# Optimization experiments

Hardware: AMD Instinct MI355X
Metric: run time of the kernel (lower is better)

## Reference

```python
"""Hybrid streaming-encoder layer: parallel head groups (MLA + RWKV-7) inside a macaron pair of half-step SwiGLU FFNs, adaLN-conditioned.

Inputs:
  x          (BATCH, SEQ, D_MODEL) float32 residual stream
  c          (BATCH, D_MODEL) float32 per-sequence conditioning vector
  positions  (BATCH, SEQ) int32 absolute stream positions (rotary)
  plus per-layer parameters stacked on a leading DEPTH axis.
Output: (BATCH, SEQ, D_MODEL).
"""
import jax, jax.numpy as jnp
from jax import lax

D_MODEL = 1024
BATCH = 8
SEQ = 8192
DEPTH = 1

CHUNK = 64
Q_BLOCK = 128
D_MIX = D_MODEL
MLA_HEADS = 4
MLA_NOPE = 128
MLA_ROPE = 64
MLA_V = 128
MLA_WIDTH = MLA_HEADS * MLA_V
Q_LORA = 384
KV_LORA = 256
ROPE_BASE = 10000.0
RWKV_HEAD = 64
RWKV_WIDTH = D_MIX - MLA_WIDTH
RWKV_HEADS = RWKV_WIDTH // RWKV_HEAD
DECAY_LORA = 64
AAA_LORA = 64
GATE_LORA = 128
MLA_COLS = Q_LORA + KV_LORA + MLA_ROPE
RWKV_COLS = 3 * RWKV_WIDTH + DECAY_LORA + AAA_LORA + GATE_LORA
IN_COLS = MLA_COLS + RWKV_COLS
D_FF = 2816
NORM_EPS = 1e-6
GN_EPS = 64e-5
N_MOD = 9


def rmsnorm(x, g, eps=NORM_EPS):
    x32 = x.astype(jnp.float32)
    y = x32 * lax.rsqrt(jnp.mean(x32 * x32, axis=-1, keepdims=True) + eps)
    return (y * g.astype(jnp.float32)).astype(x.dtype)


def modulate(u, shift, scale):
    return u * (1.0 + scale[:, None, :]) + shift[:, None, :]


def swiglu(u, w_gate, w_up, w_down):
    return (jax.nn.silu(u @ w_gate) * (u @ w_up)) @ w_down


def apply_rot(x, cos, sin):
    half = x.shape[-1] // 2
    x32 = x.astype(jnp.float32)
    x1, x2 = x32[..., :half], x32[..., half:]
    return jnp.concatenate([x1 * cos - x2 * sin, x2 * cos + x1 * sin], axis=-1).astype(x.dtype)


def mla_group(p_q, p_kv, p_kr, cos, sin, q_norm_g, w_uq, kv_norm_g, w_ukv):
    """Multi-head latent attention, block-causal over chunks. Returns (B, S, MLA_WIDTH)."""
    B, S, _ = p_q.shape
    q = (rmsnorm(p_q, q_norm_g) @ w_uq).reshape(B, S, MLA_HEADS, MLA_NOPE + MLA_ROPE)
    q_nope = q[..., :MLA_NOPE]
    q_rope = apply_rot(q[..., MLA_NOPE:], cos[:, :, None, :], sin[:, :, None, :])
    kv = (rmsnorm(p_kv, kv_norm_g) @ w_ukv).reshape(B, S, MLA_HEADS, MLA_NOPE + MLA_V)
    k_nope, v = kv[..., :MLA_NOPE], kv[..., MLA_NOPE:]
    k_rope = apply_rot(p_kr, cos, sin)
    nb = S // Q_BLOCK
    qn_b = q_nope.reshape(B, nb, Q_BLOCK, MLA_HEADS, MLA_NOPE).transpose(1, 0, 2, 3, 4)
    qr_b = q_rope.reshape(B, nb, Q_BLOCK, MLA_HEADS, MLA_ROPE).transpose(1, 0, 2, 3, 4)
    key_chunk = jnp.arange(S) // CHUNK
    scale = (MLA_NOPE + MLA_ROPE) ** -0.5

    def block(args):
        qn, qr, i = args
        s = (jnp.einsum('bqhd,bkhd->bhqk', qn, k_nope)
             + jnp.einsum('bqhd,bkd->bhqk', qr, k_rope)).astype(jnp.float32) * scale
        q_chunk = (i * Q_BLOCK + jnp.arange(Q_BLOCK)) // CHUNK
        mask = key_chunk[None, :] <= q_chunk[:, None]
        s = jnp.where(mask[None, None], s, -jnp.inf)
        pr = jax.nn.softmax(s, axis=-1).astype(v.dtype)
        return jnp.einsum('bhqk,bkhd->bqhd', pr, v)

    o = lax.map(block, (qn_b, qr_b, jnp.arange(nb)))
    return o.transpose(1, 0, 2, 3, 4).reshape(B, S, MLA_WIDTH)


def rwkv7_group(p, shift_mix, w0, w2, a0, a2, g2, k_k, k_a, r_k, ln_w, ln_b):
    """RWKV-7 time mixing on its projected columns. Returns (B, S, RWKV_WIDTH)."""
    B, S, _ = p.shape
    C, H, N = RWKV_WIDTH, RWKV_HEADS, RWKV_HEAD
    f32 = jnp.float32
    p_prev = jnp.pad(p, ((0, 0), (1, 0), (0, 0)))[:, :-1]
    p = p + (p_prev - p) * shift_mix
    r, k, v = p[..., :C], p[..., C:2 * C], p[..., 2 * C:3 * C]
    o = 3 * C
    xw = p[..., o:o + DECAY_LORA]
    xa = p[..., o + DECAY_LORA:o + DECAY_LORA + AAA_LORA]
    xg = p[..., o + DECAY_LORA + AAA_LORA:]
    w_log = -jax.nn.softplus(-(w0 + jnp.tanh(xw) @ w2)) - 0.5
    decay = jnp.exp(-jnp.exp(w_log.astype(f32)))
    a = jax.nn.sigmoid(a0 + xa @ a2)
    g = jax.nn.sigmoid(xg) @ g2
    kk = (k * k_k).astype(f32).reshape(B, S, H, N)
    kk = kk / jnp.maximum(jnp.sqrt(jnp.sum(kk * kk, axis=-1, keepdims=True)), 1e-12)
    k = k * (1.0 + (a - 1.0) * k_a)
    heads = lambda t: t.astype(f32).reshape(B, S, H, N)
    r_h, k_h, v_h, a_h = heads(r), heads(k), heads(v), heads(a)
    tm = lambda t: jnp.moveaxis(t.reshape(B, S, H, N), 1, 0)

    def step(state, inp):
        r_t, w_t, k_t, v_t, aa_t, bb_t = inp
        sa = jnp.einsum('bhvk,bhk->bhv', state, aa_t)
        state = (state * w_t[:, :, None, :] + sa[..., None] * bb_t[:, :, None, :]
                 + v_t[..., None] * k_t[:, :, None, :])
        return state, jnp.einsum('bhvk,bhk->bhv', state, r_t)

    s0 = jnp.zeros((B, H, N, N), f32)
    _, y = lax.scan(step, s0, (tm(r_h), tm(decay), tm(k_h), tm(v_h), tm(-kk), tm(kk * a_h)))
    y = jnp.moveaxis(y, 0, 1)
    mu = jnp.mean(y, axis=-1, keepdims=True)
    var = jnp.mean(jnp.square(y - mu), axis=-1, keepdims=True)
    y = ((y - mu) * lax.rsqrt(var + GN_EPS)).reshape(B, S, C) * ln_w.astype(f32) + ln_b.astype(f32)
    bonus = jnp.sum(r_h * k_h * r_k.astype(f32), axis=-1, keepdims=True) * v_h
    out = (y + bonus.reshape(B, S, C)) * g.astype(f32)
    return out.astype(p.dtype)


def setup_inputs(seed: int = 0) -> dict:
    key = jax.random.key(seed)
    ks = iter(jax.random.split(key, 48))
    L, D, C = DEPTH, D_MODEL, RWKV_WIDTH

    def nrm(shape, scale):
        return scale * jax.random.normal(next(ks), shape, jnp.float32)

    def gain(shape):
        return 1.0 + nrm(shape, 0.02)

    def unif(shape, lo, hi):
        return jax.random.uniform(next(ks), shape, jnp.float32, lo, hi)

    x = nrm((BATCH, SEQ, D), 1.0)
    c = nrm((BATCH, D), 1.0)
    offset = jax.random.randint(next(ks), (BATCH, 1), 0, 4096, dtype=jnp.int32)
    positions = offset + jnp.arange(SEQ, dtype=jnp.int32)[None, :]
    return {
        "x": x,
        "c": c,
        "positions": positions,
        "w_mod": nrm((L, D, N_MOD * D), 0.5 * D ** -0.5),
        "b_mod": nrm((L, N_MOD * D), 0.02),
        "ffn1_norm_g": gain((L, D)),
        "ffn1_w_gate": nrm((L, D, D_FF), D ** -0.5),
        "ffn1_w_up": nrm((L, D, D_FF), D ** -0.5),
        "ffn1_w_down": nrm((L, D_FF, D), D_FF ** -0.5),
        "mix_norm_g": gain((L, D)),
        "w_in": nrm((L, D, IN_COLS), D ** -0.5),
        "q_norm_g": gain((L, Q_LORA)),
        "w_uq": nrm((L, Q_LORA, MLA_HEADS * (MLA_NOPE + MLA_ROPE)), Q_LORA ** -0.5),
        "kv_norm_g": gain((L, KV_LORA)),
        "w_ukv": nrm((L, KV_LORA, MLA_HEADS * (MLA_NOPE + MLA_V)), KV_LORA ** -0.5),
        "attn_out_norm_g": gain((L, MLA_WIDTH)),
        "rwkv_shift_mix": unif((L, RWKV_COLS), 0.0, 1.0),
        "rwkv_w0": unif((L, C), -5.5, 0.5),
        "rwkv_w2": nrm((L, DECAY_LORA, C), 0.1 * DECAY_LORA ** -0.5),
        "rwkv_a0": nrm((L, C), 0.1),
        "rwkv_a2": nrm((L, AAA_LORA, C), 0.5 * AAA_LORA ** -0.5),
        "rwkv_g2": nrm((L, GATE_LORA, C), GATE_LORA ** -0.5),
        "rwkv_k_k": 0.85 + nrm((L, C), 0.05),
        "rwkv_k_a": 1.0 + nrm((L, C), 0.05),
        "rwkv_r_k": nrm((L, RWKV_HEADS, RWKV_HEAD), 0.1),
        "rwkv_ln_w": gain((L, C)),
        "rwkv_ln_b": nrm((L, C), 0.02),
        "w_out": nrm((L, D_MIX, D), D_MIX ** -0.5),
        "ffn2_norm_g": gain((L, D)),
        "ffn2_w_gate": nrm((L, D, D_FF), D ** -0.5),
        "ffn2_w_up": nrm((L, D, D_FF), D ** -0.5),
        "ffn2_w_down": nrm((L, D_FF, D), D_FF ** -0.5),
        "final_norm_g": gain((D,)),
    }


def reference(x, c, positions, w_mod, b_mod, ffn1_norm_g, ffn1_w_gate, ffn1_w_up, ffn1_w_down,
              mix_norm_g, w_in, q_norm_g, w_uq, kv_norm_g, w_ukv, attn_out_norm_g,
              rwkv_shift_mix, rwkv_w0, rwkv_w2, rwkv_a0, rwkv_a2, rwkv_g2, rwkv_k_k, rwkv_k_a,
              rwkv_r_k, rwkv_ln_w, rwkv_ln_b, w_out, ffn2_norm_g, ffn2_w_gate, ffn2_w_up,
              ffn2_w_down, final_norm_g):
    half = MLA_ROPE // 2
    inv_freq = ROPE_BASE ** (-jnp.arange(half, dtype=jnp.float32) / half)
    ang = positions.astype(jnp.float32)[..., None] * inv_freq
    cos, sin = jnp.cos(ang), jnp.sin(ang)
    c_act = jax.nn.silu(c)
    h = x
    for l in range(DEPTH):
        mod = c_act @ w_mod[l] + b_mod[l]
        sh1, sc1, gt1, sh2, sc2, gt2, sh3, sc3, gt3 = jnp.split(mod, N_MOD, axis=-1)
        u = modulate(rmsnorm(h, ffn1_norm_g[l]), sh1, sc1)
        h = h + 0.5 * gt1[:, None, :] * swiglu(u, ffn1_w_gate[l], ffn1_w_up[l], ffn1_w_down[l])
        u = modulate(rmsnorm(h, mix_norm_g[l]), sh2, sc2)
        proj = u @ w_in[l]
        p_q = proj[..., :Q_LORA]
        p_kv = proj[..., Q_LORA:Q_LORA + KV_LORA]
        p_kr = proj[..., Q_LORA + KV_LORA:MLA_COLS]
        p_rw = proj[..., MLA_COLS:]
        y_a = mla_group(p_q, p_kv, p_kr, cos, sin, q_norm_g[l], w_uq[l], kv_norm_g[l], w_ukv[l])
        y_a = rmsnorm(y_a, attn_out_norm_g[l])
        y_b = rwkv7_group(p_rw, rwkv_shift_mix[l], rwkv_w0[l], rwkv_w2[l], rwkv_a0[l], rwkv_a2[l],
                          rwkv_g2[l], rwkv_k_k[l], rwkv_k_a[l], rwkv_r_k[l], rwkv_ln_w[l], rwkv_ln_b[l])
        y = jnp.concatenate([y_a, y_b], axis=-1) @ w_out[l]
        h = h + gt2[:, None, :] * y
        u = modulate(rmsnorm(h, ffn2_norm_g[l]), sh3, sc3)
        h = h + 0.5 * gt3[:, None, :] * swiglu(u, ffn2_w_gate[l], ffn2_w_up[l], ffn2_w_down[l])
    return rmsnorm(h, final_norm_g)
```

## Files before the change

kernel.hip:

```cpp
#include <hip/hip_runtime.h>
#include <hip/hip_cooperative_groups.h>
#include <cstdio>
#include <cstdint>
namespace cg = cooperative_groups;
namespace pg8 {
#define PG8_LAS __attribute__((address_space(3)))
typedef unsigned short bf16_t;
typedef short bf16x8 __attribute__((ext_vector_type(8)));
typedef float f32x4 __attribute__((ext_vector_type(4)));
typedef unsigned u32x4 __attribute__((ext_vector_type(4)));
constexpr int BM = 256, BK = 64, HALF = 128, HTB = HALF * BK * 2  , STAGE_BYTES = 8 * HTB, NXCD = 8, WGM = 8;

__host__ __device__ __forceinline__ int lds_byte(int r, int c) { const int st = (r >> 4) * 2 + (c >> 5), rr = r & 15, cc = c & 31, ob = rr * 64 + cc * 2; return st * 1024 + (ob ^ (((ob >> 9) & 1) << 5)); }
__host__ __device__ __forceinline__ void stage_rc(int b, int& R, int& C) { const int st = b / 1024, sb = b % 1024, swz = sb ^ (((sb >> 9) & 1) << 5); R = (st >> 1) * 16 + swz / 64; C = (st & 1) * 32 + (swz % 64) / 2; }
__host__ __device__ __forceinline__ int perm32(int rho) { const int n = rho >> 4, i = rho & 15; return 8 * (i >> 2) + 4 * n + (i & 3); }

struct Unit { int pm, pn; };
struct Gemm { const bf16_t* A; const bf16_t* Bt; int M, N, K; };

struct StaticOrder {
    int nM, nN, nwg, G, c;
    __host__ __device__ void init(int M, int N, int G_, int c_) { nM = M / BM; nN = N / BM; nwg = nM * nN; G = G_; c = c_; }
    __host__ __device__ bool next(int i, Unit& u) const {
        const long L = (long)i * G + c; if (L >= nwg) return false;
// ... 439 lines not shown
          KR[(size_t)row * 64 + 8 * (ri >> 2) + (ri & 3)] = (bf16)(o & 0xffffu); KR[(size_t)row * 64 + 8 * (ri >> 2) + 4 + (ri & 3)] = (bf16)(o >> 16); } }
    { const f32x4 mx = *(const f32x4*)(mix + 4 * lane);
      float cu[4] = {bf2f(m.lc.x & 0xffffu), bf2f(m.lc.x >> 16), bf2f(m.lc.y & 0xffffu), bf2f(m.lc.y >> 16)}; const float pv[4] = {bf2f(m.lp.x & 0xffffu), bf2f(m.lp.x >> 16), bf2f(m.lp.y & 0xffffu), bf2f(m.lp.y >> 16)};
#pragma unroll
      for (int e = 0; e < 4; ++e) { float p = cu[e] + (pv[e] - cu[e]) * mx[e];
          if (lane < 16) p = 1.f - 2.f / (1.f + __expf(2.f * p)); else if (lane >= 32) p = 1.f / (1.f + __expf(-p));
          cu[e] = p; }
      u32x2 w; w.x = pk2(cu[0], cu[1]); w.y = pk2(cu[2], cu[3]); *(u32x2*)(LIN + (size_t)row * 256 + 4 * lane) = w; }
}
__device__ __forceinline__ void phase_mixprep(const Args& a, int lane, int gw, int NGW, int rowEnd = MT) {
    unsigned char* ws = a.ws;
    const bf16* PM = (const bf16*)(ws + WS_PMLA); const bf16* PR = (const bf16*)(ws + WS_PRW); const int* pos = (const int*)a.in[2];
    const float invf = powf(10000.0f, -(float)(lane & 31) / 32.0f);
#pragma unroll 1
    for (int row = gw; row < rowEnd; row += 2 * NGW) { const int row2 = row + NGW; const bool has2 = row2 < rowEnd;
        MixIn A, B; mixprep_load(A, PM, PR, pos, row, lane); mixprep_load(B, PM, PR, pos, has2 ? row2 : row, lane);
        mixprep_compute(A, a, row, lane, invf); if (has2) mixprep_compute(B, a, row2, lane, invf); }
}
__device__ __forceinline__ void phase_yanorm(bf16* YC, const float* g, int lane, int gw, int NGW) {
    for (int row = gw; row < MT; row += NGW) { u32x4* p = (u32x4*)(YC + (size_t)row * DM + 8 * lane); float f[8]; unpack8(*p, f); float s = 0.f;
#pragma unroll
        for (int e = 0; e < 8; ++e) s += f[e] * f[e];
        const float rinv = rsqrtf(wave_sum(s) * (1.f / 512.f) + 1e-6f); const f32x4 g0 = *(const f32x4*)(g + 8 * lane), g1 = *(const f32x4*)(g + 8 * lane + 4);
        u32x4 o; o.x = pk2(f[0] * rinv * g0.x, f[1] * rinv * g0.y); o.y = pk2(f[2] * rinv * g0.z, f[3] * rinv * g0.w); o.z = pk2(f[4] * rinv * g1.x, f[5] * rinv * g1.y); o.w = pk2(f[6] * rinv * g1.z, f[7] * rinv * g1.w); *p = o; }
}

constexpr int AT_KSTR = 400, AT_VSTR = 144, AT_KB = 64 * AT_KSTR, AT_VB = 128 * AT_VSTR, AT_STAGE = AT_KB + AT_VB;
__device__ __forceinline__ void attn_unit(const bf16* QB, const bf16* KN, const bf16* KR, const bf16* VT, bf16* YC, LAS unsigned char* lds, int b, int h, int u, int tid, int lane, int wave) {
    const int r32 = lane & 31, hi = lane >> 5;
    const int q0 = u * 256 + wave * 32; const size_t tokq = (size_t)b * SEQ + q0 + r32;
    const int nt_unit = 4 * u + 4, nt_wave = 4 * u + (wave >> 1) + 1;
    bf16x8 qf[12];
#pragma unroll
    for (int ks = 0; ks < 12; ++ks) qf[ks] = *(const bf16x8*)(QB + tokq * 768 + h * 192 + 16 * ks + 8 * hi);
    f32x16 ot[4];
#pragma unroll
    for (int d = 0; d < 4; ++d)
#pragma unroll
        for (int i = 0; i < 16; ++i) ot[d][i] = 0.f;
    float m_run = -INFINITY, l_run = 0.f;
    unsigned knoff[2], vtoff[2]; int kndst[2], vtdst[2];
#pragma unroll
    for (int i = 0; i < 2; ++i) { const int c = tid + 512 * i; { const int row = c >> 4, cc = c & 15; knoff[i] = (unsigned)((b * SEQ + row) * 512 + h * 128 + cc * 8); kndst[i] = row * AT_KSTR + cc * 16; }
        { const int row = c >> 3, cc = c & 7; vtoff[i] = (unsigned)((h * 128 + row) * MT + b * SEQ + cc * 8); vtdst[i] = AT_KB + row * AT_VSTR + cc * 16; } }
    const unsigned kroff = (unsigned)((b * SEQ + (tid >> 3)) * 64 + (tid & 7) * 8); const int krdst = (tid >> 3) * AT_KSTR + 256 + (tid & 7) * 16;
    u32x4 kreg[3], vreg[2];
#pragma unroll
    for (int i = 0; i < 2; ++i) { kreg[i] = *(const u32x4*)(KN + knoff[i]); vreg[i] = *(const u32x4*)(VT + vtoff[i]); }
    kreg[2] = *(const u32x4*)(KR + kroff);
    __syncthreads();
#pragma unroll
    for (int i = 0; i < 2; ++i) { *(LAS u32x4*)(lds + kndst[i]) = kreg[i]; *(LAS u32x4*)(lds + vtdst[i]) = vreg[i]; }
    *(LAS u32x4*)(lds + krdst) = kreg[2];
    __syncthreads();
    for (int kt = 0; kt < nt_unit; ++kt) {
        const bool more = kt + 1 < nt_unit;
        if (more) { const unsigned t1 = (unsigned)(kt + 1) * 64u;
#pragma unroll
            for (int i = 0; i < 2; ++i) { kreg[i] = *(const u32x4*)(KN + (knoff[i] + t1 * 512u)); vreg[i] = *(const u32x4*)(VT + (vtoff[i] + t1)); }
            kreg[2] = *(const u32x4*)(KR + (kroff + t1 * 64u));
        }
        LAS unsigned char* st = lds + (kt & 1) * AT_STAGE;
        if (kt < nt_wave) {
            f32x16 sa[2];
#pragma unroll
            for (int mt = 0; mt < 2; ++mt) {
#pragma unroll
                for (int i = 0; i < 16; ++i) sa[mt][i] = 0.f;
#pragma unroll
                for (int ks = 0; ks < 12; ++ks) { const bf16x8 af = *(const LAS bf16x8*)(st + (32 * mt + r32) * AT_KSTR + 32 * ks + 16 * hi);
                    sa[mt] = __builtin_amdgcn_mfma_f32_32x32x16_bf16(af, qf[ks], sa[mt], 0, 0, 0); }
            }
            float mx = sa[0][0];
#pragma unroll
            for (int i = 1; i < 16; ++i) mx = fmaxf(mx, sa[0][i]);
#pragma unroll
            for (int i = 0; i < 16; ++i) mx = fmaxf(mx, sa[1][i]);
            mx = fmaxf(mx, __shfl_xor(mx, 32));
            const float m_new = fmaxf(m_run, mx); const float alpha = __builtin_amdgcn_exp2f(m_run - m_new); m_run = m_new;
            float ls = 0.f;
#pragma unroll
            for (int mt = 0; mt < 2; ++mt)
#pragma unroll
                for (int i = 0; i < 16; ++i) { const float p = __builtin_amdgcn_exp2f(sa[mt][i] - m_new); sa[mt][i] = p; ls += p; }
            l_run = l_run * alpha + ls;
            if (__builtin_amdgcn_ballot_w64(alpha != 1.0f) != 0ull) {
#pragma unroll
                for (int d = 0; d < 4; ++d)
#pragma unroll
                    for (int i = 0; i < 16; ++i) ot[d][i] *= alpha;
            }
#pragma unroll
            for (int mt = 0; mt < 2; ++mt)
#pragma unroll
                for (int s = 0; s < 2; ++s) { u32x4 w; w.x = pk2(sa[mt][8 * s + 0], sa[mt][8 * s + 1]); w.y = pk2(sa[mt][8 * s + 2], sa[mt][8 * s + 3]); w.z = pk2(sa[mt][8 * s + 4], sa[mt][8 * s + 5]); w.w = pk2(sa[mt][8 * s + 6], sa[mt][8 * s + 7]);
                    const bf16x8 pf = __builtin_bit_cast(bf16x8, w);
#pragma unroll
                    for (int d = 0; d < 4; ++d) { const bf16x8 vf = *(const LAS bf16x8*)(st + AT_KB + (32 * d + r32) * AT_VSTR + 64 * mt + 32 * s + 16 * hi);
                        ot[d] = __builtin_amdgcn_mfma_f32_32x32x16_bf16(vf, pf, ot[d], 0, 0, 0); } }
        }
        if (more) { LAS unsigned char* nx = lds + ((kt + 1) & 1) * AT_STAGE;
#pragma unroll
            for (int i = 0; i < 2; ++i) { *(LAS u32x4*)(nx + kndst[i]) = kreg[i]; *(LAS u32x4*)(nx + vtdst[i]) = vreg[i]; }
            *(LAS u32x4*)(nx + krdst) = kreg[2];
        }
        __syncthreads();
    }
    const float linv = 1.f / (l_run + __shfl_xor(l_run, 32));
    bf16* orow = YC + tokq * DM + h * 128;
#pragma unroll
    for (int d = 0; d < 4; ++d)
#pragma unroll
        for (int g = 0; g < 4; ++g) { u32x2 w; w.x = pk2(ot[d][4 * g] * linv, ot[d][4 * g + 1] * linv); w.y = pk2(ot[d][4 * g + 2] * linv, ot[d][4 * g + 3] * linv); *(u32x2*)(orow + 32 * d + 8 * g + 4 * hi) = w; }
}
constexpr int RW_BLK = 8, RW_VEC = 6 * 64, RW_LDS_WAVE = RW_BLK * RW_VEC * 4;
__device__ __forceinline__ void rw_shift8(const bf16* PR, const float* mix, size_t tok, int s, int col, float* cur) {
    float prv[8]; unpack8(*(const u32x4*)(PR + tok * 1792 + col), cur);
    u32x4 pw = {0u, 0u, 0u, 0u}; if (s > 0) pw = *(const u32x4*)(PR + (tok - 1) * 1792 + col); unpack8(pw, prv);
    const f32x4 m0 = *(const f32x4*)(mix + col), m1 = *(const f32x4*)(mix + col + 4);
#pragma unroll
    for (int e = 0; e < 4; ++e) { cur[e] += (prv[e] - cur[e]) * m0[e]; cur[e + 4] += (prv[e + 4] - cur[e + 4]) * m1[e]; }
}
__device__ __forceinline__ void rw_prep(const Args& a, LAS float* blk, int b, int h, int s0, int lane) {
    unsigned char* ws = a.ws;
    const bf16* PR = (const bf16*)(ws + WS_PRW); const float* DEC = (const float*)(ws + WS_DEC); const bf16* AL = (const bf16*)(ws + WS_AL);
    const float* mix = (const float*)a.in[16]; const float* k_k = (const float*)a.in[22]; const float* k_a = (const float*)a.in[23];
    const int tt = lane >> 3, k0 = 8 * (lane & 7), ch = h * 64 + k0; const int s = s0 + tt; const size_t tok = (size_t)b * SEQ + s;
    LAS float* o = blk + tt * RW_VEC + k0;
    { float r[8]; rw_shift8(PR, mix, tok, s, ch, r); *(LAS f32x4*)(o + 256) = (f32x4){r[0], r[1], r[2], r[3]}; *(LAS f32x4*)(o + 260) = (f32x4){r[4], r[5], r[6], r[7]}; }
    __builtin_amdgcn_sched_barrier(0);
    { float r[8]; rw_shift8(PR, mix, tok, s, 1024 + ch, r); *(LAS f32x4*)(o + 320) = (f32x4){r[0], r[1], r[2], r[3]}; *(LAS f32x4*)(o + 324) = (f32x4){r[4], r[5], r[6], r[7]}; }
    __builtin_amdgcn_sched_barrier(0);
    { const f32x4 d0 = *(const f32x4*)(DEC + tok * 512 + ch), d1 = *(const f32x4*)(DEC + tok * 512 + ch + 4); *(LAS f32x4*)(o) = d0; *(LAS f32x4*)(o + 4) = d1; }
    __builtin_amdgcn_sched_barrier(0);
    float kc[8]; rw_shift8(PR, mix, tok, s, 512 + ch, kc);
    float al[8]; unpack8(*(const u32x4*)(AL + tok * 512 + ch), al);
    const f32x4 kk0 = *(const f32x4*)(k_k + ch), kk1 = *(const f32x4*)(k_k + ch + 4), ka0 = *(const f32x4*)(k_a + ch), ka1 = *(const f32x4*)(k_a + ch + 4);
    float kk[8], ss = 0.f;
#pragma unroll
    for (int e = 0; e < 8; ++e) { kk[e] = kc[e] * (e < 4 ? kk0[e & 3] : kk1[e & 3]); ss += kk[e] * kk[e]; }
    ss += __shfl_xor(ss, 1); ss += __shfl_xor(ss, 2); ss += __shfl_xor(ss, 4);
    const float rn = 1.f / fmaxf(sqrtf(ss), 1e-12f);
    f32x4 t0, t1;
#pragma unroll
    for (int e = 0; e < 4; ++e) { t0[e] = kk[e] * rn; t1[e] = kk[e + 4] * rn; }
    *(LAS f32x4*)(o + 64) = t0; *(LAS f32x4*)(o + 68) = t1;
#pragma unroll
    for (int e = 0; e < 4; ++e) { t0[e] *= al[e]; t1[e] *= al[e + 4]; }
    *(LAS f32x4*)(o + 128) = t0; *(LAS f32x4*)(o + 132) = t1;
#pragma unroll
    for (int e = 0; e < 4; ++e) { t0[e] = kc[e] * (1.f + (al[e] - 1.f) * ka0[e]); t1[e] = kc[e + 4] * (1.f + (al[e + 4] - 1.f) * ka1[e]); }
    *(LAS f32x4*)(o + 192) = t0; *(LAS f32x4*)(o + 196) = t1;
}
#define RW_LDS_FENCE() do { asm volatile("s_waitcnt lgkmcnt(0)" ::: "memory"); __builtin_amdgcn_wave_barrier(); } while (0)
template <bool IDENT>
__device__ __forceinline__ void rw_pass1(const Args& a, LAS float* blk, int item, int lane) {
    const int bh = item / RW_NC, c = item % RW_NC, b = bh >> 3, h = bh & 7;
// ... 163 lines not shown
        const f32x2 kk[4] = {{P##ka.x, P##ka.y}, {P##ka.z, P##ka.w}, {P##kb.x, P##kb.y}, {P##kb.z, P##kb.w}}, ww[4] = {{P##wa.x, P##wa.y}, {P##wa.z, P##wa.w}, {P##wb.x, P##wb.y}, {P##wb.z, P##wb.w}}; \
        const f32x2 bq[4] = {{P##ba.x, P##ba.y}, {P##ba.z, P##ba.w}, {P##bb.x, P##bb.y}, {P##bb.z, P##bb.w}}, kv[4] = {{P##va.x, P##va.y}, {P##va.z, P##va.w}, {P##vbv.x, P##vbv.y}, {P##vbv.z, P##vbv.w}}; \
        const f32x2 rr[4] = {{P##ra.x, P##ra.y}, {P##ra.z, P##ra.w}, {P##rb.x, P##rb.y}, {P##rb.z, P##rb.w}}; \
        const f32x2 d0 = (s0[0] * kk[0] + s0[1] * kk[1]) + (s0[2] * kk[2] + s0[3] * kk[3]), d1 = (s1[0] * kk[0] + s1[1] * kk[1]) + (s1[2] * kk[2] + s1[3] * kk[3]); \
        f32x2 t0[4], t1[4]; \
        _Pragma("unroll") for (int i = 0; i < 4; ++i) { t0[i] = kv[i] * P##vv.x; t1[i] = kv[i] * P##vv.y; s0[i] = s0[i] * ww[i]; s1[i] = s1[i] * ww[i]; } \
        const float sa0 = -red8(d0.x + d0.y), sa1 = -red8(d1.x + d1.y); \
        f32x2 y0 = {0.f, 0.f}, y1 = {0.f, 0.f}; \
        _Pragma("unroll") for (int i = 0; i < 4; ++i) { s0[i] += t0[i] + bq[i] * sa0; s1[i] += t1[i] + bq[i] * sa1; y0 += s0[i] * rr[i]; y1 += s1[i] * rr[i]; } \
        const float ya = red8(y0.x + y0.y), yb1 = red8(y1.x + y1.y); \
        if (kq == 0) yb[(tt_) * 32] = (f32x4){ya, P##ct * P##vv.x, yb1, P##ct * P##vv.y}; } while (0)
                f32x4 Aka, Akb, Awa, Awb, Aba, Abb, Ava, Avbv, Ara, Arb, Bka, Bkb, Bwa, Bwb, Bba, Bbb, Bva, Bvbv, Bra, Brb; f32x2 Avv, Bvv; float Act, Bct;
                SQ_LOAD(A, 0);
#pragma unroll 1
                for (int tt = 0; tt < SQ_BLK; tt += 2) {
                    SQ_LOAD(B, tt + 1);
                    SQ_STEP(A, tt);
                    if (tt + 2 < SQ_BLK) SQ_LOAD(A, tt + 2);
                    SQ_STEP(B, tt + 1);
                }
            }
            __syncthreads();
        }
    }
}
constexpr int WY_T = 16, WY_NCH = SEQ / WY_T, WY_NP = 6;
constexpr int WY_AZ = 0, WY_AY1 = 2048, WY_AU = 4096, WY_AY2 = 5120, WY_AS = 6144, WY_VT = 10240, WY_PT = 12288, WY_SCR = 12544, WY_SLOT = 12544 + 5120, WY_FLAGS = WY_NP * WY_SLOT;
__device__ __forceinline__ int wy_perm_off(int t, int k) { const int n = k >> 4; return (n >> 1) * 1024 + t * 64 + ((k >> 2) & 3) * 16 + ((n & 1) * 4 + (k & 3)) * 2; }
__device__ __forceinline__ float red64(float v) { v += DPPF(v, 0xB1); v += DPPF(v, 0x4E); v += DPPF(v, 0x141); v += DPPF(v, 0x140); v += __shfl_xor(v, 16); v += __shfl_xor(v, 32); return v; }
__device__ __forceinline__ unsigned short bf1(float x) { return (unsigned short)(pk2(x, 0.f) & 0xffffu); }
#define WY_FENCE() do { asm volatile("s_waitcnt lgkmcnt(0)" ::: "memory"); __builtin_amdgcn_wave_barrier(); } while (0)
constexpr int WY_STGSZ = 6528, WY_STG = WY_NP * WY_SLOT + 64;
__device__ __forceinline__ void wy_issue(const Args& a, LAS unsigned char* stg, int b, int h, int c, int lane, float (&dec)[WY_T], float (&al)[WY_T], float (&rn)[WY_T]) {
    unsigned char* ws = a.ws;
    const bf16* PR = (const bf16*)(ws + WS_PRW); const float* DEC = (const float*)(ws + WS_DEC); const bf16* AL = (const bf16*)(ws + WS_AL); const float* CT = (const float*)(ws + WS_CT);
    const size_t tok0 = (size_t)b * SEQ + (size_t)c * WY_T; const int ch = h * 64 + lane;
#pragma unroll
    for (int j = 0; j < 7; ++j) { const int idx = j * 64 + lane;
        if (idx < 408) { const int row = idx >> 3, trel = row / 3, vec = row - 3 * trel; size_t tk = tok0 + trel; tk = (tk == 0) ? 1 : tk;
            __builtin_amdgcn_global_load_lds((const unsigned*)(PR + (tk - 1) * 1792 + vec * 512 + h * 64 + (idx & 7) * 8), (LAS unsigned*)(stg + j * 1024), 16, 0, 0); } }
#pragma unroll
    for (int t = 0; t < WY_T; ++t) { dec[t] = DEC[(tok0 + t) * 512 + ch]; al[t] = bf2f(AL[(tok0 + t) * 512 + ch]); rn[t] = CT[(tok0 + t) * 8 + h]; }
}
__device__ __forceinline__ void wy_build1(const Args& a, LAS unsigned char* slot, const LAS unsigned char* stg, int h, int c, int lane, const float (&dec)[WY_T], const float (&alr)[WY_T], const float (&rn)[WY_T]) {
    const int ch = h * 64 + lane;
    const float mixr = ((const float*)a.in[16])[ch], mixk = ((const float*)a.in[16])[512 + ch], mixv = ((const float*)a.in[16])[1024 + ch];
    const float k_k = ((const float*)a.in[22])[ch], k_a = ((const float*)a.in[23])[ch];
    float bv[WY_T], kv[WY_T], Pt[WY_T], vx[WY_T];
    const LAS unsigned short* sg = (const LAS unsigned short*)stg + lane;
    float pr = bf2f(sg[0]), pk = bf2f(sg[64]), pvv = bf2f(sg[128]);
    if (c == 0) { pr = 0.f; pk = 0.f; pvv = 0.f; }
    float Pcum = 1.f;
    LAS unsigned char* scr = slot + WY_SCR;
#pragma unroll
    for (int t = 0; t < WY_T; ++t) {
        const float cr = bf2f(sg[(3 * (t + 1)) * 64]), ck = bf2f(sg[(3 * (t + 1) + 1) * 64]), cv = bf2f(sg[(3 * (t + 1) + 2) * 64]);
        const float w = dec[t], al = alr[t];
        const float r = cr + (pr - cr) * mixr, kx = ck + (pk - ck) * mixk; vx[t] = cv + (pvv - cv) * mixv; pr = cr; pk = ck; pvv = cv;
        const float kkn = kx * k_k * rn[t];
        bv[t] = kkn * al; kv[t] = kx * (1.f + (al - 1.f) * k_a);
        const float Pprev = Pcum; Pcum *= w; const float invP = __builtin_amdgcn_rcpf(Pcum); Pt[t] = invP;
        const int po = wy_perm_off(t, lane);
        *(LAS unsigned short*)(slot + WY_AZ + po) = bf1(-kkn * Pprev); *(LAS unsigned short*)(slot + WY_AY1 + po) = bf1(r * Pcum);
        *(LAS unsigned short*)(scr + po) = bf1(bv[t] * invP); *(LAS unsigned short*)(scr + 2048 + po) = bf1(kv[t] * invP);
    }
    { u32x4 w0, w1; w0.x = pk2(vx[0], vx[1]); w0.y = pk2(vx[2], vx[3]); w0.z = pk2(vx[4], vx[5]); w0.w = pk2(vx[6], vx[7]); w1.x = pk2(vx[8], vx[9]); w1.y = pk2(vx[10], vx[11]); w1.z = pk2(vx[12], vx[13]); w1.w = pk2(vx[14], vx[15]);
      *(LAS u32x4*)(slot + WY_VT + lane * 32) = w0; *(LAS u32x4*)(slot + WY_VT + lane * 32 + 16) = w1; }
    *(LAS float*)(slot + WY_PT + lane * 4) = Pcum;
#pragma unroll
    for (int g = 0; g < 4; ++g) { float bh4[4], kh4[4];
#pragma unroll
        for (int j = 0; j < 4; ++j) { const float sc = Pcum * Pt[4 * g + j]; bh4[j] = bv[4 * g + j] * sc; kh4[j] = kv[4 * g + j] * sc; }
        u32x4 w; w.x = pk2(bh4[0], bh4[1]); w.y = pk2(bh4[2], bh4[3]); w.z = pk2(kh4[0], kh4[1]); w.w = pk2(kh4[2], kh4[3]);
        *(LAS u32x4*)(slot + WY_AS + (lane >> 4) * 1024 + (lane & 15) * 64 + g * 16) = w; }
}
__device__ __forceinline__ void wy_build2(LAS unsigned char* slot, int lane) {
    LAS unsigned char* scr = slot + WY_SCR;
    const int row = lane & 15, g = lane >> 4; const int fo = row * 64 + g * 16;
    f32x4 m1 = {0.f, 0.f, 0.f, 0.f}, m2 = m1, m3 = m1, m4 = m1;
#pragma unroll
    for (int s = 0; s < 2; ++s) { const bf16x8 fa = *(const LAS bf16x8*)(slot + WY_AZ + s * 1024 + fo), fr = *(const LAS bf16x8*)(slot + WY_AY1 + s * 1024 + fo), fb = *(const LAS bf16x8*)(scr + s * 1024 + fo), fk = *(const LAS bf16x8*)(scr + 2048 + s * 1024 + fo);
        m1 = __builtin_amdgcn_mfma_f32_16x16x32_bf16(fa, fb, m1, 0, 0, 0); m2 = __builtin_amdgcn_mfma_f32_16x16x32_bf16(fa, fk, m2, 0, 0, 0);
        m3 = __builtin_amdgcn_mfma_f32_16x16x32_bf16(fr, fb, m3, 0, 0, 0); m4 = __builtin_amdgcn_mfma_f32_16x16x32_bf16(fr, fk, m4, 0, 0, 0); }
    WY_FENCE();
#pragma unroll
    for (int i = 0; i < 4; ++i) { const int t = 4 * g + i; const bool lo = row < t, le = row <= t;
        *(LAS float*)(scr + (t * 16 + row) * 4) = lo ? m1[i] : 0.f; *(LAS float*)(scr + 1024 + (t * 16 + row) * 4) = lo ? m2[i] : 0.f;
        *(LAS float*)(scr + 2048 + (t * 16 + row) * 4) = le ? m3[i] : 0.f; *(LAS float*)(scr + 3072 + (t * 16 + row) * 4) = le ? m4[i] : 0.f; }
    WY_FENCE();
    { float x[WY_T];
#pragma unroll
      for (int t = 0; t < WY_T; ++t) x[t] = (t == row) ? 1.f : 0.f;
#pragma unroll
      for (int t = 1; t < WY_T; ++t) { float acc = x[t];
#pragma unroll
          for (int s4 = 0; s4 < (t + 3) / 4; ++s4) { const f32x4 mr = *(const LAS f32x4*)(scr + (t * 16 + 4 * s4) * 4);
#pragma unroll
              for (int e = 0; e < 4; ++e) if (4 * s4 + e < t) acc += mr[e] * x[4 * s4 + e]; }
          x[t] = acc; }
      if (lane < 16) {
#pragma unroll
          for (int t = 0; t < WY_T; ++t) *(LAS float*)(scr + 4096 + (t * 16 + row) * 4) = x[t]; } }
    WY_FENCE();
    { const int t = lane >> 2, gq = lane & 3; f32x4 tm = {0.f, 0.f, 0.f, 0.f};
#pragma unroll
      for (int s4 = 0; s4 < 4; ++s4) { const f32x4 ti = *(const LAS f32x4*)(scr + 4096 + (t * 16 + 4 * s4) * 4);
#pragma unroll
          for (int e = 0; e < 4; ++e) { const f32x4 mr = *(const LAS f32x4*)(scr + 1024 + ((4 * s4 + e) * 16 + 4 * gq) * 4); tm += mr * ti[e]; } }
      const f32x4 ti4 = *(const LAS f32x4*)(scr + 4096 + (t * 16 + 4 * gq) * 4), m34 = *(const LAS f32x4*)(scr + 2048 + (t * 16 + 4 * gq) * 4), m44 = *(const LAS f32x4*)(scr + 3072 + (t * 16 + 4 * gq) * 4);
      u32x4 w; w.x = pk2(ti4.x, ti4.y); w.y = pk2(ti4.z, ti4.w); w.z = pk2(tm.x, tm.y); w.w = pk2(tm.z, tm.w); *(LAS u32x4*)(slot + WY_AU + t * 64 + gq * 16) = w;
      w.x = pk2(m34.x, m34.y); w.y = pk2(m34.z, m34.w); w.z = pk2(m44.x, m44.y); w.w = pk2(m44.z, m44.w); *(LAS u32x4*)(slot + WY_AY2 + t * 64 + gq * 16) = w; }
    WY_FENCE();
}
__device__ __forceinline__ void rw_wy(const Args& a, LAS unsigned char* lds, int bh, int tid) {
    const int b = bh >> 3, h = bh & 7, wave = __builtin_amdgcn_readfirstlane(tid >> 6), lane = tid & 63;
    LAS int* flags = (LAS int*)(lds + WY_FLAGS);
    static_assert(WY_STG + WY_NP * WY_STGSZ <= LDS_BYTES - 32, "WY LDS map");
// ... 158 lines not shown
        unsigned nloc = b.st[0], nx = b.st[1];
        if (nloc == 0u) { xcd_barrier_complete(bar, b.x, nloc, nx); b.st[0] = nloc; b.st[1] = nx; }
        const unsigned old = xb_add(&bar[XB_XSUB(b.x)], 1u);
        const unsigned gen = old / nloc;
        if (old + 1u == (gen + 1u) * nloc) {
            __builtin_amdgcn_fence(__ATOMIC_RELEASE, "agent");
            asm volatile("s_waitcnt vmcnt(0)" ::: "memory");
            const unsigned og = xb_add(&bar[XB_TOP], 1u);
            const unsigned tg = og / nx;
            if (og + 1u == (tg + 1u) * nx) xb_add(&bar[XB_TOPGEN], 1u);
            else XB_SPIN(xb_ld(&bar[XB_TOPGEN]) == tg, bar);
            __builtin_amdgcn_fence(__ATOMIC_ACQUIRE, "agent");
            xb_add(&bar[XB_XGEN(b.x)], 1u);
            asm volatile("s_waitcnt vmcnt(0)" ::: "memory");
        } else {
            XB_SPIN(xb_ld(&bar[XB_XGEN(b.x)]) == gen, bar);
            __builtin_amdgcn_fence(__ATOMIC_ACQUIRE, "agent");
            asm volatile("s_waitcnt vmcnt(0)" ::: "memory");
        }
    }
    __syncthreads();
}

__global__ void __launch_bounds__(512, 2) mk_fwd(Args a) {
    extern __shared__ __attribute__((aligned(16))) unsigned char lds_raw[];
    LAS unsigned char* lds = (LAS unsigned char*)lds_raw;
    cg::grid_group grid = cg::this_grid();
    int tid = threadIdx.x, lane = tid & 63, wave = __builtin_amdgcn_readfirstlane(tid >> 6);
    const int G = gridDim.x; int gw = blockIdx.x * 8 + wave; const int NGW = G * 8;
#define RELAUNDER() do { tid = threadIdx.x; asm volatile("" : "+v"(tid)); lane = tid & 63; wave = __builtin_amdgcn_readfirstlane(tid >> 6); gw = blockIdx.x * 8 + wave; } while (0)
    unsigned char* ws = a.ws;
    const float* x = (const float*)a.in[0]; float* hbuf = a.out;
    const float* MOD = (const float*)(ws + WS_MOD);
    bf16* U = (bf16*)(ws + WS_U); bf16* ACT = (bf16*)(ws + WS_ACT);
    using pg8::Gemm; using pg8::StaticOrder;

#ifndef ONLY
#define ONLY -1
#endif
#define PH(n) (ONLY < 0 || ONLY == (n))
#ifndef SKIPMASK
#define SKIPMASK 0
#endif
#ifndef DUP
#define DUP -1
#endif
#define REP(n) for (int rep_ = 0; rep_ < ((DUP == (n)) ? 2 : 1); ++rep_)
    unsigned* barw = (unsigned*)(ws + WS_BAR);
    if (blockIdx.x == 0) for (int i = threadIdx.x; i < XCD_BAR_WORDS; i += 512) barw[i] = 0u;
    volatile LAS unsigned* bst = (volatile LAS unsigned*)(lds + LDS_BYTES - 32);
    if (threadIdx.x < 2) bst[threadIdx.x] = 0u;
    __syncthreads();
    if (PH(0)) REP(0) {
    if (blockIdx.x == 0 && threadIdx.x == 0) { *(unsigned*)(a.ws + WS_CTR) = 0u; *((unsigned*)(a.ws + WS_CTR) + 64) = 0u; }
    phase_prologue(a, lds, tid, lane, wave); }
    grid.sync(); RELAUNDER();
    XcdBarrier xbar = xcd_barrier_post(barw, bst);
#if DUP == 99
    for (int i_ = 0; i_ < 16; ++i_) xcd_barrier(xbar);
#endif
    if (PH(1)) REP(1)
    phase_normmod(x, (const float*)a.in[5], MOD, 0, 1024, U, lane, gw, NGW);
    xcd_barrier(xbar); RELAUNDER();
    if (PH(2))
    REP(2)
    { Gemm g{U, (const bf16*)(ws + WS_WGU1), MT, 2 * FF, DM}; StaticOrder S; S.init(MT, 2 * FF, G, (int)blockIdx.x); pg8::EpiSwiglu E{ACT, FF};
      pg8::gemm_phase<pg8::EpiSwiglu, StaticOrder, true, true>(lds, g, S, E); }
    xcd_barrier(xbar); RELAUNDER();
    if (PH(3)) REP(3)
    { Gemm g{ACT, (const bf16*)(ws + WS_WD1), MT, DM, FF}; StaticOrder S; S.init(MT, DM, G, (int)blockIdx.x); pg8::EpiResid E{x, hbuf, MOD + 2048, 0.5f};
      pg8::gemm_phase<pg8::EpiResid, StaticOrder, true, true>(lds, g, S, E); }
    xcd_barrier(xbar); RELAUNDER();
    if (PH(1))
    phase_normmod(hbuf, (const float*)a.in[9], MOD, 3072, 4096, U, lane, gw, NGW);
    xcd_barrier(xbar); RELAUNDER();
    if (PH(5)) REP(5)
    { Gemm g{U, (const bf16*)(ws + WS_WIN), MT, 2560, DM}; StaticOrder S; S.init(MT, 2560, G, (int)blockIdx.x); pg8::EpiProj E{(bf16*)(ws + WS_PMLA), (bf16*)(ws + WS_PRW)};
      pg8::gemm_phase<pg8::EpiProj, StaticOrder, true, true>(lds, g, S, E); }
    xcd_barrier(xbar); RELAUNDER();
    if (PH(6)) REP(6)
    phase_mixprep(a, lane, gw, NGW);
    xcd_barrier(xbar); RELAUNDER();
    {
    if (PH(7)) REP(71)
    { Gemm g{(const bf16*)(ws + WS_QN), (const bf16*)(ws + WS_WUQ), MT, 768, 384 + (G >> 20)}; StaticOrder S; S.init(MT, 768, G, (int)blockIdx.x); pg8::EpiQ E{(bf16*)(ws + WS_QB), (const float*)(ws + WS_CS), 0.07216878364870322f * 1.4426950408889634f};
      pg8::gemm_phase<pg8::EpiQ, StaticOrder, true, true>(lds, g, S, E); }
    if (PH(8)) REP(72)
    { Gemm g{(const bf16*)(ws + WS_KVN), (const bf16*)(ws + WS_WK), MT, 512, 256 + (G >> 20)}; StaticOrder S; S.init(MT, 512, G, (int)blockIdx.x); pg8::EpiPlain E{(bf16*)(ws + WS_KN), 512};
      pg8::gemm_phase<pg8::EpiPlain, StaticOrder, true, true>(lds, g, S, E); }
    if (PH(9)) REP(73)
    { Gemm g{(const bf16*)(ws + WS_WV), (const bf16*)(ws + WS_KVN), 512, MT, 256 + (G >> 20)}; StaticOrder S; S.init(512, MT, G, (int)blockIdx.x); pg8::EpiVT E{(bf16*)(ws + WS_VT), (size_t)MT};
      pg8::gemm_phase<pg8::EpiVT, StaticOrder, true, true>(lds, g, S, E); }
    if (PH(10)) REP(74)
    { Gemm g{(const bf16*)(ws + WS_LIN), (const bf16*)(ws + WS_WLORA), MT, 1536, 256 + (G >> 20)}; StaticOrder S; S.init(MT, 1536, G, (int)blockIdx.x); pg8::EpiLora E{(float*)(ws + WS_DEC), (bf16*)(ws + WS_AL), U, (const float*)a.in[17], (const float*)a.in[19]};
      pg8::gemm_phase<pg8::EpiLora, StaticOrder, true, true>(lds, g, S, E); }
    }
    xcd_barrier(xbar); RELAUNDER();
    if (PH(11)) REP(30) {
        unsigned* qctr = (unsigned*)(ws + WS_CTR) + 64 * rep_;
        REP(21)
        for (int bh = blockIdx.x; bh < 64; bh += G) { rw_wy(a, lds, bh, tid); }
        volatile LAS unsigned* qslot = (volatile LAS unsigned*)(lds + LDS_BYTES - 16);
        for (;;) {
            if (tid == 0) *qslot = atomicAdd(qctr, 1u);
            __syncthreads();
            const unsigned idx = *qslot;
            if (idx >= 1024u) break;
            const int u = 31 - (int)(idx >> 5), bh = (int)(idx & 31u);
            attn_unit((const bf16*)(ws + WS_QB), (const bf16*)(ws + WS_KN), (const bf16*)(ws + WS_KR), (const bf16*)(ws + WS_VT), U, lds, bh >> 2, bh & 3, u, tid, lane, wave);
        }
    }
    xcd_barrier(xbar); RELAUNDER();
    if (PH(13)) phase_mixpost(a, lane, gw, NGW);
    xcd_barrier(xbar); RELAUNDER();
    if (PH(3))
    { Gemm g{U, (const bf16*)(ws + WS_WOUT), MT, DM, DM}; StaticOrder S; S.init(MT, DM, G, (int)blockIdx.x); pg8::EpiResid E{hbuf, hbuf, MOD + 5120, 1.0f};
      pg8::gemm_phase<pg8::EpiResid, StaticOrder, true, true>(lds, g, S, E); }
    xcd_barrier(xbar); RELAUNDER();
    if (PH(1))
    phase_normmod(hbuf, (const float*)a.in[28], MOD, 6144, 7168, U, lane, gw, NGW);
    xcd_barrier(xbar); RELAUNDER();
    if (PH(2))
    { Gemm g{U, (const bf16*)(ws + WS_WGU2), MT, 2 * FF, DM}; StaticOrder S; S.init(MT, 2 * FF, G, (int)blockIdx.x); pg8::EpiSwiglu E{ACT, FF};
      pg8::gemm_phase<pg8::EpiSwiglu, StaticOrder, true, true>(lds, g, S, E); }
    xcd_barrier(xbar); RELAUNDER();
    if (PH(3))
    { Gemm g{ACT, (const bf16*)(ws + WS_WD2), MT, DM, FF}; StaticOrder S; S.init(MT, DM, G, (int)blockIdx.x); pg8::EpiResid E{hbuf, hbuf, MOD + 8192, 0.5f};
      pg8::gemm_phase<pg8::EpiResid, StaticOrder, true, true>(lds, g, S, E); }
    xcd_barrier(xbar); RELAUNDER();
    if (PH(15))
    phase_finalnorm(hbuf, (const float*)a.in[32], lane, gw, NGW);
}

extern "C" void kernel_launch(void* const* d_in, const int* in_sizes, int n_in, void* d_out, int out_size, void* d_ws, size_t ws_size, hipStream_t stream) {
    static int grid = 0;
    if (grid == 0) {
        int dev = 0, cus = 0, per_cu = 0;
        hipGetDevice(&dev); hipDeviceGetAttribute(&cus, hipDeviceAttributeMultiprocessorCount, dev);
        if (hipFuncSetAttribute((const void*)mk_fwd, hipFuncAttributeMaxDynamicSharedMemorySize, LDS_BYTES) != hipSuccess) { fprintf(stderr, "kernel_launch: hipFuncSetAttribute failed\n"); grid = -1; return; }
        if (hipOccupancyMaxActiveBlocksPerMultiprocessor(&per_cu, (const void*)mk_fwd, 512, LDS_BYTES) != hipSuccess || per_cu < 1) { fprintf(stderr, "kernel_launch: occupancy query gave %d\n", per_cu); per_cu = 1; }
        (void)hipGetLastError();
        grid = cus * per_cu;
        if (n_in != 33 || ws_size < (size_t)990 * MiB) { fprintf(stderr, "kernel_launch: unexpected n_in %d / ws %zu\n", n_in, ws_size); grid = -1; return; }
    }
    if (grid < 0) return;
    Args a{};
    for (int i = 0; i < 33; ++i) a.in[i] = d_in[i];
    a.out = (float*)d_out; a.ws = (unsigned char*)d_ws;
    void* args[] = {&a};
    hipError_t e = hipLaunchCooperativeKernel((const void*)mk_fwd, dim3(grid), dim3(512), args, LDS_BYTES, stream);
    if (e != hipSuccess) fprintf(stderr, "cooperative launch failed: %s (grid %d)\n", hipGetErrorString(e), grid);
}
```

Baseline: 4.634 ms.

## Deepen attention K/V prefetch, lazy softmax rescale, per-XCD work queues, vectorize WY build

The attention unit now stages the next tile into LDS at the top of each iteration and issues global loads two tiles ahead, so load latency hides behind more compute. The online softmax only raises the running max when any lane's max exceeds it by more than 8 (in log2 units), which skips most output rescales at the cost of larger unnormalized exponentials. The single global atomic work queue becomes eight queues, one per XCD, each holding one batch's heads; a block takes from its own XCD's queue first and steals from the others when it runs dry, which is meant to improve L2 locality and reduce atomic contention. The WY-build loop is also rewritten to process two timesteps at once with packed float2 math.

```diff
diff --git a/kernel.hip b/kernel.hip
--- a/kernel.hip
+++ b/kernel.hip
@@ -515,13 +515,20 @@
 #pragma unroll
     for (int i = 0; i < 2; ++i) { *(LAS u32x4*)(lds + kndst[i]) = kreg[i]; *(LAS u32x4*)(lds + vtdst[i]) = vreg[i]; }
     *(LAS u32x4*)(lds + krdst) = kreg[2];
+    if (nt_unit > 1) {
+#pragma unroll
+        for (int i = 0; i < 2; ++i) { kreg[i] = *(const u32x4*)(KN + (knoff[i] + 64u * 512u)); vreg[i] = *(const u32x4*)(VT + (vtoff[i] + 64u)); }
+        kreg[2] = *(const u32x4*)(KR + (kroff + 64u * 64u)); }
     __syncthreads();
     for (int kt = 0; kt < nt_unit; ++kt) {
-        const bool more = kt + 1 < nt_unit;
-        if (more) { const unsigned t1 = (unsigned)(kt + 1) * 64u;
-#pragma unroll
-            for (int i = 0; i < 2; ++i) { kreg[i] = *(const u32x4*)(KN + (knoff[i] + t1 * 512u)); vreg[i] = *(const u32x4*)(VT + (vtoff[i] + t1)); }
-            kreg[2] = *(const u32x4*)(KR + (kroff + t1 * 64u));
+        if (kt + 1 < nt_unit) { LAS unsigned char* nx = lds + ((kt + 1) & 1) * AT_STAGE;
+#pragma unroll
+            for (int i = 0; i < 2; ++i) { *(LAS u32x4*)(nx + kndst[i]) = kreg[i]; *(LAS u32x4*)(nx + vtdst[i]) = vreg[i]; }
+            *(LAS u32x4*)(nx + krdst) = kreg[2];
+            if (kt + 2 < nt_unit) { const unsigned t2 = (unsigned)(kt + 2) * 64u;
+#pragma unroll
+                for (int i = 0; i < 2; ++i) { kreg[i] = *(const u32x4*)(KN + (knoff[i] + t2 * 512u)); vreg[i] = *(const u32x4*)(VT + (vtoff[i] + t2)); }
+                kreg[2] = *(const u32x4*)(KR + (kroff + t2 * 64u)); }
         }
         LAS unsigned char* st = lds + (kt & 1) * AT_STAGE;
         if (kt < nt_wave) {
@@ -540,14 +547,15 @@
 #pragma unroll
             for (int i = 0; i < 16; ++i) mx = fmaxf(mx, sa[1][i]);
             mx = fmaxf(mx, __shfl_xor(mx, 32));
-            const float m_new = fmaxf(m_run, mx); const float alpha = __builtin_amdgcn_exp2f(m_run - m_new); m_run = m_new;
+            const bool grow = __builtin_amdgcn_ballot_w64(mx - m_run > 8.0f) != 0ull;
+            const float m_new = grow ? fmaxf(m_run, mx) : m_run; const float alpha = grow ? __builtin_amdgcn_exp2f(m_run - m_new) : 1.0f; m_run = m_new;
             float ls = 0.f;
 #pragma unroll
             for (int mt = 0; mt < 2; ++mt)
 #pragma unroll
                 for (int i = 0; i < 16; ++i) { const float p = __builtin_amdgcn_exp2f(sa[mt][i] - m_new); sa[mt][i] = p; ls += p; }
             l_run = l_run * alpha + ls;
-            if (__builtin_amdgcn_ballot_w64(alpha != 1.0f) != 0ull) {
+            if (grow) {
 #pragma unroll
                 for (int d = 0; d < 4; ++d)
 #pragma unroll
@@ -561,11 +569,6 @@
 #pragma unroll
                     for (int d = 0; d < 4; ++d) { const bf16x8 vf = *(const LAS bf16x8*)(st + AT_KB + (32 * d + r32) * AT_VSTR + 64 * mt + 32 * s + 16 * hi);
                         ot[d] = __builtin_amdgcn_mfma_f32_32x32x16_bf16(vf, pf, ot[d], 0, 0, 0); } }
-        }
-        if (more) { LAS unsigned char* nx = lds + ((kt + 1) & 1) * AT_STAGE;
-#pragma unroll
-            for (int i = 0; i < 2; ++i) { *(LAS u32x4*)(nx + kndst[i]) = kreg[i]; *(LAS u32x4*)(nx + vtdst[i]) = vreg[i]; }
-            *(LAS u32x4*)(nx + krdst) = kreg[2];
         }
         __syncthreads();
     }
@@ -835,17 +838,25 @@
     if (c == 0) { pr = 0.f; pk = 0.f; pvv = 0.f; }
     float Pcum = 1.f;
     LAS unsigned char* scr = slot + WY_SCR;
-#pragma unroll
-    for (int t = 0; t < WY_T; ++t) {
-        const float cr = bf2f(sg[(3 * (t + 1)) * 64]), ck = bf2f(sg[(3 * (t + 1) + 1) * 64]), cv = bf2f(sg[(3 * (t + 1) + 2) * 64]);
-        const float w = dec[t], al = alr[t];
-        const float r = cr + (pr - cr) * mixr, kx = ck + (pk - ck) * mixk; vx[t] = cv + (pvv - cv) * mixv; pr = cr; pk = ck; pvv = cv;
-        const float kkn = kx * k_k * rn[t];
-        bv[t] = kkn * al; kv[t] = kx * (1.f + (al - 1.f) * k_a);
-        const float Pprev = Pcum; Pcum *= w; const float invP = __builtin_amdgcn_rcpf(Pcum); Pt[t] = invP;
-        const int po = wy_perm_off(t, lane);
-        *(LAS unsigned short*)(slot + WY_AZ + po) = bf1(-kkn * Pprev); *(LAS unsigned short*)(slot + WY_AY1 + po) = bf1(r * Pcum);
-        *(LAS unsigned short*)(scr + po) = bf1(bv[t] * invP); *(LAS unsigned short*)(scr + 2048 + po) = bf1(kv[t] * invP);
+    const int po0 = wy_perm_off(0, lane);
+#pragma unroll
+    for (int t = 0; t < WY_T; t += 2) {
+        const f32x2 cr = {bf2f(sg[(3 * (t + 1)) * 64]), bf2f(sg[(3 * (t + 2)) * 64])}, ck = {bf2f(sg[(3 * (t + 1) + 1) * 64]), bf2f(sg[(3 * (t + 2) + 1) * 64])}, cv = {bf2f(sg[(3 * (t + 1) + 2) * 64]), bf2f(sg[(3 * (t + 2) + 2) * 64])};
+        const f32x2 prv = {pr, cr.x}, pkv = {pk, ck.x}, pvw = {pvv, cv.x};
+        const f32x2 w = {dec[t], dec[t + 1]}, al = {alr[t], alr[t + 1]}, rnv = {rn[t], rn[t + 1]};
+        const f32x2 r = cr + (prv - cr) * mixr, kx = ck + (pkv - ck) * mixk, vxx = cv + (pvw - cv) * mixv; pr = cr.y; pk = ck.y; pvv = cv.y;
+        vx[t] = vxx.x; vx[t + 1] = vxx.y;
+        const f32x2 kkn = kx * k_k * rnv, bvv = kkn * al, kvv = kx * ((al - 1.f) * k_a + 1.f);
+        bv[t] = bvv.x; bv[t + 1] = bvv.y; kv[t] = kvv.x; kv[t + 1] = kvv.y;
+        const float P0 = Pcum * w.x, P1 = P0 * w.y; const f32x2 Pprev = {Pcum, P0}, Pc = {P0, P1}; Pcum = P1;
+        f32x2 invP; invP.x = __builtin_amdgcn_rcpf(P0); invP.y = __builtin_amdgcn_rcpf(P1); Pt[t] = invP.x; Pt[t + 1] = invP.y;
+        const f32x2 az = -(kkn * Pprev), ay = r * Pc, bt = bvv * invP, kt2 = kvv * invP;
+        const unsigned waz = pk2(az.x, az.y), way = pk2(ay.x, ay.y), wbt = pk2(bt.x, bt.y), wkt = pk2(kt2.x, kt2.y);
+        const int po = po0 + t * 64;
+        *(LAS unsigned short*)(slot + WY_AZ + po) = (unsigned short)waz; *(LAS unsigned short*)(slot + WY_AZ + po + 64) = (unsigned short)(waz >> 16);
+        *(LAS unsigned short*)(slot + WY_AY1 + po) = (unsigned short)way; *(LAS unsigned short*)(slot + WY_AY1 + po + 64) = (unsigned short)(way >> 16);
+        *(LAS unsigned short*)(scr + po) = (unsigned short)wbt; *(LAS unsigned short*)(scr + po + 64) = (unsigned short)(wbt >> 16);
+        *(LAS unsigned short*)(scr + 2048 + po) = (unsigned short)wkt; *(LAS unsigned short*)(scr + 2048 + po + 64) = (unsigned short)(wkt >> 16);
     }
     { u32x4 w0, w1; w0.x = pk2(vx[0], vx[1]); w0.y = pk2(vx[2], vx[3]); w0.z = pk2(vx[4], vx[5]); w0.w = pk2(vx[6], vx[7]); w1.x = pk2(vx[8], vx[9]); w1.y = pk2(vx[10], vx[11]); w1.z = pk2(vx[12], vx[13]); w1.w = pk2(vx[14], vx[15]);
       *(LAS u32x4*)(slot + WY_VT + lane * 32) = w0; *(LAS u32x4*)(slot + WY_VT + lane * 32 + 16) = w1; }
@@ -1110,7 +1121,7 @@
     if (threadIdx.x < 2) bst[threadIdx.x] = 0u;
     __syncthreads();
     if (PH(0)) REP(0) {
-    if (blockIdx.x == 0 && threadIdx.x == 0) { *(unsigned*)(a.ws + WS_CTR) = 0u; *((unsigned*)(a.ws + WS_CTR) + 64) = 0u; }
+    if (blockIdx.x == 0 && threadIdx.x < 8) *((unsigned*)(a.ws + WS_CTR) + 16 * threadIdx.x) = 0u;
     phase_prologue(a, lds, tid, lane, wave); }
     grid.sync(); RELAUNDER();
     XcdBarrier xbar = xcd_barrier_post(barw, bst);
@@ -1159,12 +1170,16 @@
         REP(21)
         for (int bh = blockIdx.x; bh < 64; bh += G) { rw_wy(a, lds, bh, tid); }
         volatile LAS unsigned* qslot = (volatile LAS unsigned*)(lds + LDS_BYTES - 16);
+        const unsigned myq = xb_xcc_id() & 7u;
         for (;;) {
-            if (tid == 0) *qslot = atomicAdd(qctr, 1u);
+            if (tid == 0) { unsigned code = 0xffffffffu;
+                for (unsigned s = 0; s < 8u; ++s) { const unsigned q = (myq + s) & 7u; const unsigned idx = atomicAdd(qctr + 16 * q, 1u); if (idx < 128u) { code = q * 128u + idx; break; } }
+                *qslot = code; }
             __syncthreads();
-            const unsigned idx = *qslot;
-            if (idx >= 1024u) break;
-            const int u = 31 - (int)(idx >> 5), bh = (int)(idx & 31u);
+            const unsigned code = *qslot;
+            if (code == 0xffffffffu) break;
+            const unsigned q = code >> 7, idx = code & 127u;
+            const int u = 31 - (int)(idx >> 2), bh = (int)(4u * q + (idx & 3u));
             attn_unit((const bf16*)(ws + WS_QB), (const bf16*)(ws + WS_KN), (const bf16*)(ws + WS_KR), (const bf16*)(ws + WS_VT), U, lds, bh >> 2, bh & 3, u, tid, lane, wave);
         }
     }
```

New measurement: 4.577 ms. Within noise of the previous version (-1.2%).
